# Kernel tuning notes

Hardware: AMD Instinct MI355X
Metric: run time of the kernel (lower is better)

The kernel has to match this reference:

```python
import jax
import jax.numpy as jnp
from jax import lax

D_MODEL = 1024
BATCH = 4
SEQ = 4096
DEPTH = 2
DEC_BATCH = 128
DEC_SEQ = 1
PAST_LEN = 2048
PAGE_SIZE = 128

EPS = 1e-6
D_CONV = D_MODEL // 2
CONV_W = 3
D_CHUNK = D_MODEL // 2
N_CHUNK_HEADS = 4
CHUNK_HD = D_CHUNK // N_CHUNK_HEADS
CHUNK = 128
HEAD_DIM = 64
N_HEADS = D_MODEL // HEAD_DIM
N_KV = 4
HPG = N_HEADS // N_KV
CMP_BLOCK = 32
CMP_STRIDE = 16
SEL_BLOCK = 64
TOP_N = 16
WINDOW = 512
QBLOCK = 128
ROPE_THETA = 10000.0
SCALE = HEAD_DIM ** -0.5
NEG_INF = -1e30
FORCE_BONUS = 1e4
D_FF = ((8 * D_MODEL + 2) // 3 + 255) // 256 * 256


def rmsnorm(x, g):
    xf = x.astype(jnp.float32)
    y = xf * lax.rsqrt(jnp.mean(xf * xf, axis=-1, keepdims=True) + EPS)
    return (y * g.astype(jnp.float32)).astype(x.dtype)


def rope(x, pos):
    half = HEAD_DIM // 2
    inv = ROPE_THETA ** (-jnp.arange(half, dtype=jnp.float32) * 2.0 / HEAD_DIM)
    ang = pos.astype(jnp.float32)[:, None] * inv[None, :]
    shape = (pos.shape[0],) + (1,) * (x.ndim - 3) + (HEAD_DIM,)
    cos = jnp.concatenate([jnp.cos(ang), jnp.cos(ang)], -1).reshape(shape)
    sin = jnp.concatenate([jnp.sin(ang), jnp.sin(ang)], -1).reshape(shape)
    xf = x.astype(jnp.float32)
    rot = jnp.concatenate([-xf[..., half:], xf[..., :half]], -1)
    return (xf * cos + rot * sin).astype(x.dtype)


def swiglu(x, w_in, w_out):
    a, b = jnp.split(x @ w_in, 2, axis=-1)
    return (jax.nn.silu(a) * b) @ w_out


def chunk_mix(v, w_spatial, b_spatial):
    n, t, _ = v.shape
    nch = -(-t // CHUNK)
    tp = nch * CHUNK
    vp = jnp.pad(v, ((0, 0), (0, tp - t), (0, 0))).reshape(n, nch, CHUNK, N_CHUNK_HEADS, CHUNK_HD)
    causal = jnp.tril(jnp.ones((CHUNK, CHUNK), dtype=bool))
    w = jnp.where(causal[None], w_spatial, 0)
    mixed = jnp.einsum('hts,ncshd->ncthd', w, vp) + b_spatial.T[:, :, None]
    return mixed.reshape(n, tp, D_CHUNK)[:, :t]


def conv_chunk_mixer(x, conv_hist, w_in0, conv_w, norm_v, w_spatial, b_spatial, w_out0):
    t = x.shape[1]
    h = x @ w_in0
    b_gate, c_gate, h_conv, u, v = jnp.split(
        h, [D_CONV, 2 * D_CONV, 3 * D_CONV, 3 * D_CONV + D_CHUNK], axis=-1)
    z = c_gate * h_conv
    zh = jnp.concatenate([conv_hist.astype(z.dtype), z], axis=1)
    conv = conv_w[0] * zh[:, 0:t]
    for j in range(1, CONV_W):
        conv = conv + conv_w[j] * zh[:, j:j + t]
    y_conv = b_gate * conv
    vn = rmsnorm(jax.nn.gelu(v), norm_v)
    y_chunk = jax.nn.gelu(u) * chunk_mix(vn, w_spatial, b_spatial)
    y = jnp.concatenate([y_conv, y_chunk], axis=-1) @ w_out0
    return y, zh[:, -(CONV_W - 1):], vn


def nsa_project(x, w_in1):
    n, t, _ = x.shape
    h = x @ w_in1
    q_dim = N_HEADS * HEAD_DIM
    kv_dim = 6 * N_KV * HEAD_DIM
    q = h[..., :q_dim].reshape(n, t, N_KV, HPG, HEAD_DIM)
    kv = h[..., q_dim:q_dim + kv_dim].reshape(n, t, 6, N_KV, HEAD_DIM)
    gates = jax.nn.sigmoid(h[..., q_dim + kv_dim:].astype(jnp.float32)).astype(x.dtype)
    return q, kv, gates.reshape(n, t, N_KV, HPG, 3)


def compress(k, pe, w):
    n, l, g, d = k.shape
    nseg = -(-l // CMP_STRIDE)
    kp = jnp.pad(k, ((0, 0), (0, nseg * CMP_STRIDE - l), (0, 0), (0, 0)))
    seg = kp.reshape(n, nseg, CMP_STRIDE, g, d)
    r = CMP_BLOCK // CMP_STRIDE
    nc = nseg - r + 1
    blocks = jnp.concatenate([seg[:, i:i + nc] for i in range(r)], axis=2)
    return jnp.einsum('nclgd,lde->ncge', blocks + pe[:, None, :], w)


def nsa_core(q, q_rot, qpos, ck, cv, fetch, wk, wv, wpos, gates, key_len):
    b, nq = q.shape[0], q.shape[1]
    nc = ck.shape[1]
    t = qpos[:, None]
    s = jnp.einsum('bqghd,bngd->bghqn', q, ck).astype(jnp.float32) * SCALE
    cvalid = (jnp.arange(nc) * CMP_STRIDE + CMP_BLOCK - 1)[None, :] <= t
    p_cmp = jnp.where(cvalid, jax.nn.softmax(jnp.where(cvalid, s, NEG_INF), axis=-1), 0.0)
    o_cmp = jnp.einsum('bghqn,bngd->bqghd', p_cmp.astype(cv.dtype), cv)
    ns = -(-key_len // SEL_BLOCK)
    cstart = jnp.arange(nc) * CMP_STRIDE
    sstart = jnp.arange(ns) * SEL_BLOCK
    overlap = ((cstart[:, None] < sstart[None, :] + SEL_BLOCK)
               & (cstart[:, None] + CMP_BLOCK > sstart[None, :])).astype(jnp.float32)
    imp = jnp.einsum('bghqn,nj->bgqj', p_cmp, overlap)
    cur = (qpos // SEL_BLOCK)[:, None]
    jj = jnp.arange(ns)[None, :]
    forced = (jj == 0) | (jj == cur) | (jj == cur - 1)
    svalid = sstart[None, :] <= t
    score = jnp.where(svalid, imp + jnp.where(forced, FORCE_BONUS, 0.0), NEG_INF)
    _, idx = lax.top_k(score, min(TOP_N, ns))
    kpos = (idx[..., None] * SEL_BLOCK + jnp.arange(SEL_BLOCK)).reshape(b, N_KV, nq, -1)
    k_sel, v_sel = fetch(kpos)
    s = jnp.einsum('bqghd,bgqkd->bghqk', q_rot, k_sel).astype(jnp.float32) * SCALE
    smask = (kpos <= qpos[None, None, :, None])[:, :, None]
    p_slc = jax.nn.softmax(jnp.where(smask, s, NEG_INF), axis=-1)
    o_slc = jnp.einsum('bghqk,bgqkd->bqghd', p_slc.astype(v_sel.dtype), v_sel)
    s = jnp.einsum('bqghd,bwgd->bghqw', q_rot, wk).astype(jnp.float32) * SCALE
    dist = t - wpos[None, :]
    wmask = (wpos[None, :] >= 0) & (dist >= 0) & (dist < WINDOW)
    p_win = jax.nn.softmax(jnp.where(wmask, s, NEG_INF), axis=-1)
    o_win = jnp.einsum('bghqw,bwgd->bqghd', p_win.astype(wv.dtype), wv)
    o = gates[..., 0:1] * o_cmp + gates[..., 1:2] * o_slc + gates[..., 2:3] * o_win
    return o.reshape(b, nq, N_HEADS * HEAD_DIM)


def nsa_prompt(x, w_in1, pe_cmp, w_cmp, w_out1):
    n, t, _ = x.shape
    pos = jnp.arange(t)
    q, kv, gates = nsa_project(x, w_in1)
    q_rot = rope(q, pos)
    k_cmp, v_cmp = kv[:, :, 0], kv[:, :, 1]
    k_slc, v_slc = rope(kv[:, :, 2], pos), kv[:, :, 3]
    k_win, v_win = rope(kv[:, :, 4], pos), kv[:, :, 5]
    ck = compress(k_cmp, pe_cmp[0], w_cmp[0])
    cv = compress(v_cmp, pe_cmp[1], w_cmp[1])
    pad = ((0, 0), (WINDOW, 0), (0, 0), (0, 0))
    kw_pad = jnp.pad(k_win, pad)
    vw_pad = jnp.pad(v_win, pad)
    bi = jnp.arange(n)[:, None, None, None]
    gi = jnp.arange(N_KV)[None, :, None, None]

    def fetch(kpos):
        p = jnp.clip(kpos, 0, t - 1)
        return k_slc[bi, p, gi], v_slc[bi, p, gi]

    def block(i):
        qs = i * QBLOCK
        qpos = qs + jnp.arange(QBLOCK)
        wpos = qs - WINDOW + jnp.arange(WINDOW + QBLOCK)
        qb = lax.dynamic_slice_in_dim(q, qs, QBLOCK, axis=1)
        qrb = lax.dynamic_slice_in_dim(q_rot, qs, QBLOCK, axis=1)
        gb = lax.dynamic_slice_in_dim(gates, qs, QBLOCK, axis=1)
        wk = lax.dynamic_slice_in_dim(kw_pad, qs, WINDOW + QBLOCK, axis=1)
        wv = lax.dynamic_slice_in_dim(vw_pad, qs, WINDOW + QBLOCK, axis=1)
        return nsa_core(qb, qrb, qpos, ck, cv, fetch, wk, wv, wpos, gb, t)

    o = lax.map(block, jnp.arange(t // QBLOCK))
    o = jnp.moveaxis(o, 0, 1).reshape(n, t, N_HEADS * HEAD_DIM)
    y = o @ w_out1
    kv_rows = jnp.stack([k_cmp, v_cmp, k_slc, v_slc], axis=2)
    win_rows = jnp.stack([k_win, v_win], axis=2)[:, t - min(WINDOW, t):]
    return y, kv_rows, win_rows


def nsa_sample(x, cache_kv, cache_win, page_table, w_in1, pe_cmp, w_cmp, w_out1):
    n, s_len, _ = x.shape
    past_len = page_table.shape[1] * PAGE_SIZE
    wb = cache_win.shape[1]
    qpos = past_len + jnp.arange(s_len)
    q, kv, gates = nsa_project(x, w_in1)
    q_rot = rope(q, qpos)
    k_cmp, v_cmp = kv[:, :, 0], kv[:, :, 1]
    k_slc, v_slc = rope(kv[:, :, 2], qpos), kv[:, :, 3]
    k_win, v_win = rope(kv[:, :, 4], qpos), kv[:, :, 5]
    past_cmp = cache_kv[page_table, :, 0:2].reshape(n, past_len, 2, N_KV, HEAD_DIM)
    ck = compress(jnp.concatenate([past_cmp[:, :, 0], k_cmp], axis=1), pe_cmp[0], w_cmp[0])
    cv = compress(jnp.concatenate([past_cmp[:, :, 1], v_cmp], axis=1), pe_cmp[1], w_cmp[1])
    bi = jnp.arange(n)[:, None, None, None]
    gi = jnp.arange(N_KV)[None, :, None, None]

    def fetch(kpos):
        pc = jnp.clip(kpos, 0, past_len - 1)
        phys = page_table[bi, pc // PAGE_SIZE]
        off = pc % PAGE_SIZE
        kp = cache_kv[phys, off, 2, gi]
        vp = cache_kv[phys, off, 3, gi]
        pn = jnp.clip(kpos - past_len, 0, s_len - 1)
        is_past = (kpos < past_len)[..., None]
        return jnp.where(is_past, kp, k_slc[bi, pn, gi]), jnp.where(is_past, vp, v_slc[bi, pn, gi])

    wk = jnp.concatenate([cache_win[:, :, 0], k_win], axis=1)
    wv = jnp.concatenate([cache_win[:, :, 1], v_win], axis=1)
    wpos = jnp.concatenate([past_len - wb + jnp.arange(wb), qpos])
    o = nsa_core(q, q_rot, qpos, ck, cv, fetch, wk, wv, wpos, gates, past_len + s_len)
    y = o @ w_out1
    kv_rows = jnp.stack([k_cmp, v_cmp, k_slc, v_slc], axis=2)
    win_rows = jnp.stack([k_win, v_win], axis=2)
    return y, kv_rows, win_rows


def setup_inputs(seed: int = 0) -> dict:
    key = jax.random.key(seed)
    ks = jax.random.split(key, 24)
    f32 = jnp.float32

    def nrm(k, shape, scale):
        return jax.random.normal(k, shape, f32) * scale

    n_pages = PAST_LEN // PAGE_SIZE
    n_used = DEC_BATCH * n_pages
    n_phys = n_used + max(1, n_used // 4)
    page_table = jax.random.permutation(ks[0], n_phys)[:n_used].reshape(DEC_BATCH, n_pages).astype(jnp.int32)
    win_buf = min(WINDOW, PAST_LEN)
    in1_cols = N_HEADS * HEAD_DIM + 6 * N_KV * HEAD_DIM + 3 * N_HEADS
    return {
        "x_prompt": nrm(ks[1], (BATCH, SEQ, D_MODEL), 1.0),
        "x_sample": nrm(ks[2], (DEC_BATCH, DEC_SEQ, D_MODEL), 1.0),
        "state_conv": nrm(ks[3], (DEC_BATCH, CONV_W - 1, D_CONV), 1.0),
        "cache_kv": nrm(ks[4], (n_phys, PAGE_SIZE, 4, N_KV, HEAD_DIM), 1.0),
        "cache_win": nrm(ks[5], (DEC_BATCH, win_buf, 2, N_KV, HEAD_DIM), 1.0),
        "page_table": page_table,
        "norm_mix": 1.0 + nrm(ks[6], (DEPTH, D_MODEL), 0.05),
        "norm_ffn": 1.0 + nrm(ks[7], (DEPTH, D_MODEL), 0.05),
        "norm_final": 1.0 + nrm(ks[8], (D_MODEL,), 0.05),
        "w_in0": nrm(ks[9], (D_MODEL, 3 * D_CONV + 2 * D_CHUNK), D_MODEL ** -0.5),
        "conv_w": nrm(ks[10], (CONV_W, D_CONV), CONV_W ** -0.5),
        "norm_v": 1.0 + nrm(ks[11], (D_CHUNK,), 0.05),
# ... rest of the reference not shown
```

## Files before the change

### kernel.hip

```cpp
#include <hip/hip_runtime.h>
#include <cstdio>
#include <cstdint>
#include <cmath>
namespace pg8 {
#define PG8_LAS __attribute__((address_space(3)))
typedef unsigned short bf16_t;
typedef short bf16x8 __attribute__((ext_vector_type(8)));
typedef float f32x4 __attribute__((ext_vector_type(4)));
typedef unsigned u32x4 __attribute__((ext_vector_type(4)));
constexpr int BM = 256, BK = 64, HALF = 128, HTB = HALF * BK * 2  , STAGE_BYTES = 8 * HTB, NXCD = 8, WGM = 8;

__host__ __device__ __forceinline__ int lds_byte(int r, int c) { const int st = (r >> 4) * 2 + (c >> 5), rr = r & 15, cc = c & 31, ob = rr * 64 + cc * 2; return st * 1024 + (ob ^ (((ob >> 9) & 1) << 5)); }
__host__ __device__ __forceinline__ void stage_rc(int b, int& R, int& C) { const int st = b / 1024, sb = b % 1024, swz = sb ^ (((sb >> 9) & 1) << 5); R = (st >> 1) * 16 + swz / 64; C = (st & 1) * 32 + (swz % 64) / 2; }
__host__ __device__ __forceinline__ int perm32(int rho) { const int n = rho >> 4, i = rho & 15; return 8 * (i >> 2) + 4 * n + (i & 3); }

struct Unit { int pm, pn; };
struct Gemm { const bf16_t* A; const bf16_t* Bt; int M, N, K; };

struct StaticOrder {
    int nM, nN, nwg, G, c;
    __host__ __device__ void init(int M, int N, int G_, int c_) { nM = M / BM; nN = N / BM; nwg = nM * nN; G = G_; c = c_; }
    __host__ __device__ bool next(int i, Unit& u) const {
        const long L = (long)i * G + c; if (L >= nwg) return false;
        int wgid = (int)L; { const int q = nwg / NXCD, r = nwg % NXCD, xcd = wgid % NXCD, off = wgid / NXCD; wgid = (xcd < r ? xcd * (q + 1) : r * (q + 1) + (xcd - r) * q) + off; }
// ... 47 lines not shown
                for (int bj = 0; bj < 2; ++bj) { const f32x4 v0 = acc[ai][bj][m][0] * rs, v1 = acc[ai][bj][m][1] * rs;
                    u32x4 w; w.x = cvt_pk_bf16(v0[0], v0[1]); w.y = cvt_pk_bf16(v0[2], v0[3]); w.z = cvt_pk_bf16(v1[0], v1[1]); w.w = cvt_pk_bf16(v1[2], v1[3]);
                    *(u32x4*)(rowp + bj * HALF) = w;
                    if (VSS && u.pn >= 8) {
#pragma unroll
                        for (int i = 0; i < 4; ++i) { const float g0 = gelu_tanh(v0[i]), g1 = gelu_tanh(v1[i]); gs += g0 * g0 + g1 * g1; } } }
                if (VSS && u.pn >= 8) {
                    gs += __int_as_float(__builtin_amdgcn_ds_swizzle(__float_as_int(gs), 0x1F | (16 << 10)));
                    { auto rr = __builtin_amdgcn_permlane32_swap(__float_as_uint(gs), __float_as_uint(gs), false, false); gs = __uint_as_float(rr[0]) + __uint_as_float(rr[1]); }
                    if (fq == 0) VSS[(size_t)row * 8 + (u.pn - 8) * 4 + wc] = gs; } }
    }
};
struct EpiSwiGLU {
    static constexpr bool PERM = true, AFTER_DRAIN = false;
    bf16_t* O; int ldc; const float* SS;
    __device__ __forceinline__ void operator()(const f32x4 (&acc)[2][2][4][2], const Unit& u, int wr, int wc, int fr, int fq) const {
        const int row0 = u.pm * BM + wr * 64 + fr, col0 = u.pn * HALF + wc * 32 + 8 * fq;
        float rsv[2][4]; wave_row_rs(SS, u.pm * BM + wr * 64, fr, fq, rsv);
#pragma unroll
        for (int ai = 0; ai < 2; ++ai)
#pragma unroll
            for (int m = 0; m < 4; ++m) { const int row = row0 + ai * HALF + m * 16; const float rs = rsv[ai][m];
                float o[8];
#pragma unroll
                for (int n = 0; n < 2; ++n)
#pragma unroll
                    for (int i = 0; i < 4; ++i) { const float a = acc[ai][0][m][n][i] * rs, b = acc[ai][1][m][n][i] * rs;
                        const float e = __builtin_amdgcn_exp2f(-1.4426950408889634f * a); o[n * 4 + i] = a * __builtin_amdgcn_rcpf(1.0f + e) * b; }
                u32x4 w; w.x = cvt_pk_bf16(o[0], o[1]); w.y = cvt_pk_bf16(o[2], o[3]); w.z = cvt_pk_bf16(o[4], o[5]); w.w = cvt_pk_bf16(o[6], o[7]);
                *(u32x4*)(O + (size_t)row * ldc + col0) = w; }
    }
};
template <bool FIRST> struct EpiResid {
    static_assert(!FIRST, "the residual source is the bf16 stream");
    static constexpr bool PERM = true, AFTER_DRAIN = false;
    const float* xp; const float* xs; bf16_t* XB; float* SS;
    __device__ __forceinline__ void operator()(const f32x4 (&acc)[2][2][4][2], const Unit& u, int wr, int wc, int fr, int fq) const {
        const int row0 = u.pm * BM + wr * 64 + fr, col0 = u.pn * BM + wc * 32 + 8 * fq;
        bf16_t* base = XB + (size_t)row0 * 1024 + col0;
        u32x4 res[2][4][2];
#pragma unroll
        for (int ai = 0; ai < 2; ++ai)
#pragma unroll
            for (int m = 0; m < 4; ++m)
#pragma unroll
                for (int bj = 0; bj < 2; ++bj) res[ai][m][bj] = *(const u32x4*)(base + (size_t)(ai * HALF + m * 16) * 1024 + bj * HALF);
        __builtin_amdgcn_sched_barrier(0);
#pragma unroll
        for (int ai = 0; ai < 2; ++ai)
#pragma unroll
            for (int m = 0; m < 4; ++m) { const int row = row0 + ai * HALF + m * 16;
// ... 189 lines not shown
#undef PG8_WAIT_L
#undef PG8_BAR
#undef PG8_SCHED
}
}

constexpr int NWAVES = 8;
constexpr int D = 1024, SEQ = 4096, NBATCH = 4, NP = NBATCH * SEQ, NSMP = 128, MR = NP + NSMP, MP = 16640;
constexpr int N_IN0 = 2560, DFF = 2816, N_FF2 = 2 * DFF, N_IN1 = 2608, N_IN1P = 2816;
constexpr int PAST = 2048;
constexpr float RMS_EPS = 1e-6f;
constexpr float C2 = 0.125f * 1.4426950408889634f;
static_assert(pg8::ROWS_REAL == MR && pg8::ROWS_PROMPT == NP, "row constants");
constexpr size_t OFF_Y = 0, OFF_YS = 16777216, OFF_CSP = 16908288, OFF_CSS = 16912384, OFF_CVS = 17043456, OFF_KVP = 17108992, OFF_KVS = 33886208, OFF_WINP = 34017280, OFF_WINS = 35065856, OUT_TOTAL = 35131392;
constexpr size_t MiB = 1u << 20, HMiB = 1u << 19;
constexpr size_t WS_CTL = 0, CTL_ZERO_BYTES = 1 * MiB;
constexpr size_t WS_W0IN = 2 * MiB, WS_W0OUT = 7 * MiB, WS_WFI0 = 9 * MiB, WS_WFI1 = 20 * MiB, WS_WFO0 = 31 * MiB, WS_WFO1 = 36 * MiB + HMiB, WS_W1IN = 42 * MiB, WS_W1OUT = 47 * MiB + HMiB, WS_WCMP = 49 * MiB + HMiB;
constexpr size_t WS_SS = 50 * MiB, WS_CBIAS = 52 * MiB, WS_VSS = 52 * MiB + 65536, WS_G = 53 * MiB;
constexpr size_t WS_X = 64 * MiB, WS_XB = 129 * MiB, WS_H0 = 162 * MiB, WS_YC = 244 * MiB, WS_ACT = 277 * MiB, WS_H1 = 367 * MiB, WS_Q = 546 * MiB, WS_QR = 579 * MiB, WS_O = 612 * MiB;
constexpr size_t WS_CMPA = 645 * MiB, WS_KVB = 901 * MiB, WS_PQ = 949 * MiB, WS_END = 1085 * MiB;
constexpr int CMP_ROWS_S = 131072, CMP_ROWS = CMP_ROWS_S + 8192;
constexpr size_t KVB_TY = (size_t)16 * SEQ * 64;
static_assert(WS_CMPA + (size_t)CMP_ROWS_S * 1024 * 2 == WS_KVB, "the prompt k_cmp/v_cmp rows follow the sample rows");
constexpr int CW_TMO = 0, CW_BAR = 4096, CW_FLAG = 16384, CW_QUEUE = 32768;
constexpr int RING_OFF = 0, RING_BYTES = 131072;
constexpr int LDSCTL_OFF = 133120, MISC_OFF = LDSCTL_OFF + 320;
constexpr int LDS_BYTES = 147456;
static_assert(MISC_OFF + 128 <= LDS_BYTES, "LDS map");

#define GAS __attribute__((address_space(1)))
#define LAS __attribute__((address_space(3)))
typedef unsigned short bf16;
typedef unsigned u32x4 __attribute__((ext_vector_type(4)));
typedef unsigned u32x2 __attribute__((ext_vector_type(2)));
typedef float f32x4 __attribute__((ext_vector_type(4)));
typedef float f32x16 __attribute__((ext_vector_type(16)));
typedef short bf16x8 __attribute__((ext_vector_type(8)));
typedef short s16x4 __attribute__((ext_vector_type(4)));
typedef GAS unsigned gu32;
#define RLX_AGENT __ATOMIC_RELAXED, __HIP_MEMORY_SCOPE_AGENT
#define LDS_WAIT() asm volatile("s_waitcnt lgkmcnt(0)" ::: "memory")
#define VM_WAIT() asm volatile("s_waitcnt vmcnt(0)" ::: "memory")
typedef float f32x2_t __attribute__((ext_vector_type(2))); typedef __bf16 bf16x2_t __attribute__((ext_vector_type(2)));
__device__ __forceinline__ unsigned pk2(float lo, float hi) { f32x2_t v = {lo, hi}; bf16x2_t b = __builtin_convertvector(v, bf16x2_t); return __builtin_bit_cast(unsigned, b); }
__device__ __forceinline__ float bflo(unsigned w) { return __uint_as_float(w << 16); }
__device__ __forceinline__ float bfhi(unsigned w) { return __uint_as_float(w & 0xffff0000u); }
__device__ __forceinline__ float bf1(bf16 b) { return __uint_as_float((unsigned)b << 16); }
// ... 110 lines not shown
    else if ((r -= TR_IN1) < TR_OUT) { t.W = a.w_out1; t.ldw = D; t.k0 = 64 * (r / 32); t.n0 = 32 * (r % 32); t.WT = (bf16*)(ws + WS_W1OUT); t.K = D; t.drow0 = t.n0; }
    else { r -= TR_OUT; const int th = r >> 5, q = r & 31;
        t.W = a.w_cmp + (size_t)th * 1024 * 64; t.ldw = 64; t.k0 = 64 * (q >> 1); t.n0 = 32 * (q & 1); t.WT = (bf16*)(ws + WS_WCMP); t.K = 1024; t.drow0 = th * 64 + 32 * (q & 1); }
    if (t.drow1 < 0) t.drow1 = t.drow0 + 16;
}
__device__ __forceinline__ void tr_load(const TrItem& t, float (&v)[32], int lane) {
    const int n = lane & 31, kh = lane >> 5; const float* wp = t.W + (size_t)(t.k0 + kh) * t.ldw + t.n0 + (n < t.nvalid ? n : 0);
#pragma unroll
    for (int i = 0; i < 32; ++i) v[i] = wp[(size_t)(2 * i) * t.ldw];
}
__device__ __forceinline__ void tr_finish(const TrItem& t, const float (&v)[32], LAS float* scr, int lane) {
    const int n = lane & 31, kh = lane >> 5;
#pragma unroll
    for (int i = 0; i < 32; ++i) { float x = n < t.nvalid ? v[i] : 0.f; if (t.g) x *= t.g[t.k0 + 2 * i + kh]; scr[(2 * i + kh) * 33 + n] = x; }
    LDS_WAIT(); asm volatile("" ::: "memory");
    const int c = lane & 7;
#pragma unroll
    for (int j = 0; j < 4; ++j) { const int nn = (lane >> 3) + 8 * j; const LAS float* s = scr + (8 * c) * 33 + nn;
        u32x4 o; o.x = pk2(s[0 * 33], s[1 * 33]); o.y = pk2(s[2 * 33], s[3 * 33]); o.z = pk2(s[4 * 33], s[5 * 33]); o.w = pk2(s[6 * 33], s[7 * 33]);
        const int dr = nn < 16 ? t.drow0 + nn : t.drow1 + nn - 16;
        *(u32x4*)(t.WT + (size_t)dr * t.K + t.k0 + 8 * c) = o; }
    LDS_WAIT(); asm volatile("" ::: "memory");
}
constexpr int TRG_N0 = TR_IN0 + TR_FI, TRG_N1 = TR_OUT + TR_FI, TRG_N2 = TR_FO + TR_IN1 + TR_CMP, TRG_N3 = TR_FO + TR_OUT;
static_assert(TRG_N0 + TRG_N1 + TRG_N2 + TRG_N3 == TR_NITEMS, "transpose groups");
__device__ __forceinline__ int tr_group_item(int grp, int j) {
    constexpr int O_OUT0 = TR_IN0, O_FI0 = O_OUT0 + TR_OUT, O_FI1 = O_FI0 + TR_FI, O_FO0 = O_FI1 + TR_FI, O_FO1 = O_FO0 + TR_FO, O_IN1 = O_FO1 + TR_FO, O_OUT1 = O_IN1 + TR_IN1, O_CMP = O_OUT1 + TR_OUT;
    if (grp == 0) return j < TR_IN0 ? j : O_FI1 + (j - TR_IN0);
    if (grp == 1) return O_OUT0 + j;
    if (grp == 2) { if (j < TR_FO) return O_FO0 + j; j -= TR_FO; if (j < TR_IN1) return O_IN1 + j; return O_CMP + (j - TR_IN1); }
    return j < TR_FO ? O_FO1 + j : O_OUT1 + (j - TR_FO);
}
__device__ __forceinline__ void tr_run(const P0Args& a, int grp, int nitems, int wk, int nwk, LAS float* scr, int lane) {
    if (wk < nitems) {
        TrItem A, B; float va[32], vb[32];
        tr_decode(a, tr_group_item(grp, wk), A); tr_load(A, va, lane);
#pragma unroll 1
        for (int it = wk; it < nitems; it += 2 * nwk) {
            const int i1 = it + nwk; const bool h1 = i1 < nitems; tr_decode(a, tr_group_item(grp, h1 ? i1 : it), B); tr_load(B, vb, lane);
            __builtin_amdgcn_sched_barrier(0);
            tr_finish(A, va, scr, lane);
            const int i2 = it + 2 * nwk; const bool h2 = i2 < nitems; tr_decode(a, tr_group_item(grp, h2 ? i2 : it), A); tr_load(A, va, lane);
            __builtin_amdgcn_sched_barrier(0);
            if (h1) tr_finish(B, vb, scr, lane);
        }
    }
}
__device__ __forceinline__ void p0_prologue(const P0Args& a, LAS unsigned char* lds, int gw, int NGW, int wave, int lane) {
    LAS float* scr = (LAS float*)(lds + RING_OFF + wave * 16384);
    unsigned char* ws = a.ws;
    tr_run(a, 0, TRG_N0, gw, NGW, scr, lane);
// ... 125 lines not shown
#pragma unroll
    for (int k = 0; k < 8; ++k) { const float hist0 = h0p[k], hist1 = h1p[k]; h1v[k] = hist1;
        yc[k] = bgf[k] * (a.conv_w[ch + k] * hist0 + a.conv_w[512 + ch + k] * hist1 + a.conv_w[1024 + ch + k] * z0[k]);
        vn[k] = gv[k] * r * a.norm_v[ch + k]; ym[k] = gelu_t(uf[k]) * (w00 * vn[k] + b0); }
    u32x4 o; o.x = pk2(yc[0], yc[1]); o.y = pk2(yc[2], yc[3]); o.z = pk2(yc[4], yc[5]); o.w = pk2(yc[6], yc[7]);
    *(u32x4*)(a.YC + row * D + ch) = o;
    o.x = pk2(ym[0], ym[1]); o.y = pk2(ym[2], ym[3]); o.z = pk2(ym[4], ym[5]); o.w = pk2(ym[6], ym[7]);
    *(u32x4*)(a.YC + row * D + 512 + ch) = o;
    float* cs = a.out + OFF_CSS + (size_t)b * 1024 + ch;
    *(f32x4*)cs = (f32x4){h1v[0], h1v[1], h1v[2], h1v[3]}; *(f32x4*)(cs + 4) = (f32x4){h1v[4], h1v[5], h1v[6], h1v[7]};
    *(f32x4*)(cs + 512) = (f32x4){z0[0], z0[1], z0[2], z0[3]}; *(f32x4*)(cs + 516) = (f32x4){z0[4], z0[5], z0[6], z0[7]};
    float* cv = a.out + OFF_CVS + (size_t)b * 512 + ch;
    *(f32x4*)cv = (f32x4){vn[0], vn[1], vn[2], vn[3]}; *(f32x4*)(cv + 4) = (f32x4){vn[4], vn[5], vn[6], vn[7]};
}

__device__ __forceinline__ u32x2 pk4(f32x4 v, float s) { u32x2 o; o.x = pk2(v[0] * s, v[1] * s); o.y = pk2(v[2] * s, v[3] * s); return o; }

constexpr int CP_PITCH = 272, CP_TYPE = 32 * CP_PITCH, CP_BUF = 2 * CP_TYPE;
struct CmpArgs { const float* cache_kv; const int* page_table; const bf16* WCMP; float* PQ; unsigned* flags; };
__device__ __forceinline__ void cmp_sample_unit(const CmpArgs& a, int b, int half, LAS unsigned char* lds, int tid) {
    asm volatile("" : "+v"(tid));
    const int lane = tid & 63, w = __builtin_amdgcn_readfirstlane(tid >> 6), type = w >> 2, ntile = w & 3, i = lane & 31, hh = lane >> 5;
    const int row16 = tid >> 5, seg = row16 >> 1, lx = row16 & 1, chunk = tid & 31;
    const int ltype = chunk >> 4, lg = (chunk >> 2) & 3, ld0 = (chunk & 3) * 16;
    int phys[8];
#pragma unroll
    for (int p = 0; p < 8; ++p) phys[p] = __builtin_amdgcn_readfirstlane(a.page_table[b * 16 + half * 8 + p]);
    const float* gsrc0 = a.cache_kv + (size_t)(seg * 16 + lx) * 1024 + chunk * 16;
    LAS unsigned char* sdst = lds + ltype * CP_TYPE + (lg * 8 + seg) * CP_PITCH + (lx * 64 + ld0) * 2;
    const LAS unsigned char* ard = lds + type * CP_TYPE + i * CP_PITCH + 16 * hh;
    const bf16* brd = a.WCMP + (size_t)(type * 128 + ntile * 32 + i) * 1024 + 8 * hh;
    f32x16 acc[4];
    f32x4 rs[4][4];
#define CP_LOAD(SET, E, PH) do { const float* g_ = gsrc0 + ((size_t)(PH) * 128 + 2 * (E)) * 1024; _Pragma("unroll") for (int q_ = 0; q_ < 4; ++q_) rs[SET][q_] = *(const f32x4*)(g_ + 4 * q_); } while (0)
#define CP_STORE(SET, BUF) do { u32x4 o0_, o1_; o0_.x = pk2(rs[SET][0][0], rs[SET][0][1]); o0_.y = pk2(rs[SET][0][2], rs[SET][0][3]); o0_.z = pk2(rs[SET][1][0], rs[SET][1][1]); o0_.w = pk2(rs[SET][1][2], rs[SET][1][3]); \
        o1_.x = pk2(rs[SET][2][0], rs[SET][2][1]); o1_.y = pk2(rs[SET][2][2], rs[SET][2][3]); o1_.z = pk2(rs[SET][3][0], rs[SET][3][1]); o1_.w = pk2(rs[SET][3][2], rs[SET][3][3]); \
        *(LAS u32x4*)(sdst + (BUF) * CP_BUF) = o0_; *(LAS u32x4*)(sdst + (BUF) * CP_BUF + 16) = o1_; } while (0)
    CP_LOAD(0, 0, phys[0]); CP_LOAD(1, 0, phys[1]); CP_LOAD(2, 0, phys[2]); CP_LOAD(3, 0, phys[3]); CP_STORE(0, 0); CP_LOAD(0, 1, phys[0]);
    asm volatile("s_waitcnt lgkmcnt(0)" ::: "memory"); __builtin_amdgcn_s_barrier(); asm volatile("" ::: "memory");
#pragma unroll 1
    for (int ep = 0; ep < 16; ++ep) { const int e = ep & 7, pass = ep >> 3;
        bf16x8 bfr[8];
#pragma unroll
        for (int ks = 0; ks < 8; ++ks) bfr[ks] = *(const bf16x8*)(brd + e * 128 + ks * 16);
        if (e == 0) {
#pragma unroll
            for (int p = 0; p < 4; ++p)
#pragma unroll
                for (int r = 0; r < 16; ++r) acc[p][r] = 0.f; }
#pragma unroll
        for (int p = 0; p < 4; ++p) {
            if (p < 3 || ep < 15) CP_STORE((p + 1) & 3, (p + 1) & 1);
            { const int p5 = (p + 5) & 3, ep5 = ep + ((p + 5) >> 2);
              if (ep5 < 16) { int pa_ = phys[p5], pb_ = phys[4 + p5]; asm volatile("" : "+s"(pa_), "+s"(pb_));
                  const int ph = (ep5 >> 3) ? pb_ : pa_; CP_LOAD((p + 1) & 3, ep5 & 7, ph); } }
            __builtin_amdgcn_sched_barrier(0);
            { bf16x8 af[8];
#pragma unroll
              for (int ks = 0; ks < 8; ++ks) af[ks] = *(const LAS bf16x8*)(ard + (p & 1) * CP_BUF + ks * 32);
#pragma unroll
              for (int ks = 0; ks < 8; ++ks) acc[p] = MFMA32(af[ks], bfr[ks], acc[p]); }
            asm volatile("s_waitcnt lgkmcnt(0)" ::: "memory"); __builtin_amdgcn_s_barrier(); asm volatile("" ::: "memory");
        }
        if (e == 7) {
#pragma unroll
            for (int p = 0; p < 4; ++p)
#pragma unroll
                for (int r = 0; r < 16; ++r) { const int ri = crow(r, hh), g = ri >> 3, sg = ri & 7;
                    a.PQ[((size_t)((type * NSMP + b) * 4 + g) * 128 + (half * 8 + pass * 4 + p) * 8 + sg) * 256 + type * 128 + ntile * 32 + i] = acc[p][r]; } }
    }
#undef CP_LOAD
#undef CP_STORE
    asm volatile("s_waitcnt vmcnt(0) lgkmcnt(0)" ::: "memory"); __syncthreads();
    if (tid == 0) { __builtin_amdgcn_fence(__ATOMIC_RELEASE, "agent"); asm volatile("s_waitcnt vmcnt(0)" ::: "memory");
        (void)__hip_atomic_fetch_add(a.flags + 64 * b, 1u, __ATOMIC_RELAXED, __HIP_MEMORY_SCOPE_AGENT); }
}

__device__ __forceinline__ void cmp_prompt_unit(const bf16* __restrict__ KVB, const bf16* __restrict__ WCMP, float* __restrict__ PQ, int u, LAS unsigned char* lds, int tid) {
    asm volatile("" : "+v"(tid));
    const int lane = tid & 63, w = __builtin_amdgcn_readfirstlane(tid >> 6), i = lane & 31, hh = lane >> 5, ty = u >> 7;
    const bf16* ap = KVB + (size_t)(32 * u + i) * 1024 + 128 * w + 8 * hh;
    const bf16* bp = WCMP + (size_t)(128 * ty + i) * 1024 + 128 * w + 8 * hh;
    f32x16 acc[4];
#pragma unroll
// ... 163 lines not shown
    for (int k = 0; k < 8; ++k) { const int e = 4 * k;
        const f32x4 kv = (*(const f32x4*)(pk + e) + *(const f32x4*)(pk + 256 + 64 + e) + *(const f32x4*)(cb + e)) * keep;
        const f32x4 vv = (*(const f32x4*)(pv + 128 + e) + *(const f32x4*)(pv + 256 + 192 + e) + *(const f32x4*)(cb + 64 + e)) * keep;
        *(LAS u32x2*)(dk + (e >> 3) * 4096 + (e & 7) * 2) = pk4(kv, 1.0f); *(LAS u32x2*)(dv + e * 2) = pk4(vv, 1.0f); }
    __syncthreads();
}

__device__ __forceinline__ void attn_prompt_unit(const AttnArgs& a, int n, int g, int qt, LAS unsigned char* lds, int tid) {
    asm volatile("" : "+v"(tid));
    const int lane = tid & 63, w = tid >> 6, i = lane & 31, hh = lane >> 5, tau = i >> 2, h = i & 3;
    const int tb = 64 * qt + 8 * w, t = tb + tau; const size_t row = (size_t)n * SEQ + t; const int ng = n * 4 + g;
    LAS float* rowf = (LAS float*)(lds + A_ROWF) + w * 32;
    LAS float* impb = (LAS float*)(lds + A_IMP) + w * 512;
    bf16x8 qf[4];
#pragma unroll
    for (int st = 0; st < 4; ++st) qf[st] = *(const bf16x8*)(a.Q + row * D + (4 * g + h) * 64 + 16 * st + 8 * hh);
    const float g0 = a.G[row * 48 + g * 12 + h * 3 + 0], g1 = a.G[row * 48 + g * 12 + h * 3 + 1], g2 = a.G[row * 48 + g * 12 + h * 3 + 2];
    __syncthreads();
    f32x16 oa0, oa1;
    unsigned long long mlane = 0ull;
    {
        const LAS unsigned char* kp = lds + A_CK + hh * 4096 + kappa(i) * 16;
        const int cmax = t >= 31 ? ((t - 31) >> 4) : -1;
        float mref = 0.f, sum = 0.f, prevo = 0.f; bool seen = false; float wsum[8][4];
        f32x16 oc0, oc1;
#pragma unroll
        for (int r = 0; r < 16; ++r) { oc0[r] = 0.f; oc1[r] = 0.f; }
        const LAS unsigned char* vp = lds + A_CV + hh * 1024 + ((lane & 15) >> 2) * 64 + 32 * ((lane >> 4) & 1) + 8 * (lane & 3);
#pragma unroll
        for (int T = 0; T < 8; ++T) { f32x16 acc;
#pragma unroll
            for (int r = 0; r < 16; ++r) acc[r] = -mref;
            { bf16x8 kf[4];
#pragma unroll
              for (int st = 0; st < 4; ++st) kf[st] = *(const LAS bf16x8*)(kp + T * 512 + st * 8192);
              __builtin_amdgcn_sched_barrier(0);
#pragma unroll
              for (int st = 0; st < 4; ++st) acc = MFMA32(kf[st], qf[st], acc); }
            const int kb = 32 * T + 16 * hh; float tm = -1e30f;
#pragma unroll
            for (int r = 0; r < 16; ++r) { acc[r] = (kb + r) <= cmax ? acc[r] : -1e30f; tm = fmaxf(tm, acc[r]); }
            tm = xhalf_max(tm);
            const bool first = !seen && tm > -1e29f; const bool resc = first || (seen && tm > 8.0f);
            if (__any(resc)) {
                const float delta = resc ? tm : 0.f; const float alpha = (resc && !first) ? __builtin_amdgcn_exp2f(-delta) : 1.0f; mref += delta; sum *= alpha; prevo *= alpha; seen = seen || first;
#pragma unroll
                for (int r = 0; r < 16; ++r) acc[r] -= delta;
#pragma unroll
                for (int T2 = 0; T2 < 8; ++T2) if (T2 < T) {
#pragma unroll
                    for (int jl = 0; jl < 4; ++jl) wsum[T2][jl] *= alpha; }
                float fr[16]; row_factors(rowf, alpha, i, hh, fr);
#pragma unroll
// ... 311 lines not shown
    GRID_BAR();
    { WS_PTRS();
      { const int nwg = (MP / 256) * (N_IN0 / 256), fi_ = nwg - ((nwg - 1) / G) * G, first_idle = fi_ < G ? fi_ : 0;
        if (bx >= first_idle) { PHASE_IDS(); const P0Args pa{x_prompt, x_sample, norm_mix, norm_ffn, w_in0, w_out0, w_in1, pe_cmp, w_cmp, w_out1, w_ffn_in, w_ffn_out, ws};
            tr_run(pa, 1, TRG_N1, (bx - first_idle) * NWAVES + wave_p, (G - first_idle) * NWAVES, (LAS float*)(lds + RING_OFF + wave_p * 16384), lane_p); __syncthreads(); } }
      pg8::Gemm g{XB, W0IN, MP, N_IN0, D}; pg8::StaticOrder S; S.init(MP, N_IN0, G, bx);
      pg8::EpiScaleBf16 E{H0, N_IN0, SS, (float*)(ws_p + WS_VSS)};
      pg8::gemm_phase<pg8::EpiScaleBf16, pg8::StaticOrder, true, true>(lds + RING_OFF, g, S, E, fresh_tid(wave_s)); }
    GRID_BAR();
    { WS_PTRS(); const P2Args pa{H0, YC, conv_w, norm_v, w_spatial, b_spatial, state_conv, (const float*)(ws_p + WS_VSS), out};
      PHASE_IDS();
      for (int u = vcu; u < 512; u += G) p2_unit(pa, u, lds, tid_p);
      for (int b = gw_p; b < NSMP; b += NGW) p2_sample_row(pa, b, lane_p);
      if (gw_p >= NGW - 2) { const int type = gw_p - (NGW - 2); const float* cp = (const float*)(ws_p + WS_CBIAS + 4096) + (size_t)type * 32 * 64 + lane_p; float s = 0.f;
#pragma unroll
          for (int c = 0; c < 32; ++c) s += cp[c * 64];
          CB[type * 64 + lane_p] = s; } }
    GRID_BAR();
    { WS_PTRS(); pg8::Gemm g{YC, W0OUT, NP, D, D}; pg8::StaticOrder S; S.init(NP, D, G, bx);
      pg8::EpiResid<false> E{nullptr, nullptr, XB, SS};
      pg8::gemm_phase<pg8::EpiResid<false>, pg8::StaticOrder, true, true>(lds + RING_OFF, g, S, E, fresh_tid(wave_s));
      PHASE_IDS(); __syncthreads();
#pragma unroll 1
      for (int u2 = vcu; u2 < 128; u2 += G) skinny_resid<false>(YC, W0OUT, D, nullptr, XB, SS, u2, lds, tid_p); }
    GRID_BAR();
    { WS_PTRS();
      { const int nwg = (MP / 256) * (N_FF2 / 256), fi_ = nwg - ((nwg - 1) / G) * G, first_idle = fi_ < G ? fi_ : 0;
        if (bx >= first_idle) { PHASE_IDS(); const P0Args pa{x_prompt, x_sample, norm_mix, norm_ffn, w_in0, w_out0, w_in1, pe_cmp, w_cmp, w_out1, w_ffn_in, w_ffn_out, ws};
            tr_run(pa, 2, TRG_N2, (bx - first_idle) * NWAVES + wave_p, (G - first_idle) * NWAVES, (LAS float*)(lds + RING_OFF + wave_p * 16384), lane_p); __syncthreads(); } }
      pg8::Gemm g{XB, WFI0, MP, N_FF2, D}; pg8::StaticOrder S; S.init(MP, N_FF2, G, bx);
      pg8::EpiSwiGLU E{ACT, DFF, SS};
      pg8::gemm_phase<pg8::EpiSwiGLU, pg8::StaticOrder, true, true>(lds + RING_OFF, g, S, E, fresh_tid(wave_s)); }
    GRID_BAR();
    { WS_PTRS(); pg8::Gemm g{ACT, WFO0, NP, D, DFF}; pg8::StaticOrder S; S.init(NP, D, G, bx);
      pg8::EpiResid<false> E{nullptr, nullptr, XB, SS};
      pg8::gemm_phase<pg8::EpiResid<false>, pg8::StaticOrder, true, true>(lds + RING_OFF, g, S, E, fresh_tid(wave_s));
      PHASE_IDS(); __syncthreads();
#pragma unroll 1
      for (int u2 = vcu; u2 < 128; u2 += G) skinny_resid<false>(ACT, WFO0, DFF, nullptr, XB, SS, u2, lds, tid_p); }
    GRID_BAR();
    { WS_PTRS();
      { const int nwg = (MP / 256) * (N_IN1P / 256), fi_ = nwg - ((nwg - 1) / G) * G, first_idle = fi_ < G ? fi_ : 0;
        if (bx >= first_idle) { PHASE_IDS(); const P0Args pa{x_prompt, x_sample, norm_mix, norm_ffn, w_in0, w_out0, w_in1, pe_cmp, w_cmp, w_out1, w_ffn_in, w_ffn_out, ws};
            tr_run(pa, 3, TRG_N3, (bx - first_idle) * NWAVES + wave_p, (G - first_idle) * NWAVES, (LAS float*)(lds + RING_OFF + wave_p * 16384), lane_p); __syncthreads(); } }
      pg8::Gemm g{XB, W1IN, MP, N_IN1P, D}; pg8::StaticOrder S; S.init(MP, N_IN1P, G, bx);
      pg8::EpiNsa E{SS, Qb, QRb, KVB, GT, out, OFF_KVP, OFF_KVS, OFF_WINP, OFF_WINS, KVB_TY, C2};
      pg8::gemm_phase<pg8::EpiNsa, pg8::StaticOrder, true, true>(lds + RING_OFF, g, S, E, fresh_tid(wave_s)); }
    GRID_BAR();
    { WS_PTRS(); PHASE_IDS();
#pragma unroll 1
      for (int u = vcu; u < 256; u += G) cmp_prompt_unit(KVB, WCMP, PQ, u, lds, tid_p); }
    GRID_BAR();
    { WS_PTRS(); const AttnArgs pa{Qb, QRb, KVB, PQ, CB, GT, Ob}; PHASE_IDS();
      unsigned* flags = (unsigned*)(ws_p + WS_CTL) + CW_FLAG;
      const SmpArgs sa{Qb, QRb, PQ, CB, GT, cache_kv, cache_win, page_table, out, Ob, flags};
      const CmpArgs ca{cache_kv, page_table, WCMP, PQ, flags};
      { int last_ng = -1; const int ccls = vcu % 3; const bool sown = ((vcu / 3) & 1) == 0;
        unsigned* qctr = (unsigned*)(ws_p + WS_CTL) + CW_QUEUE;
        const int NJ = 3 * ((G / 3) / 2) + (((G / 3) & 1) ? (G % 3) : 0), NT = NJ * ((NSMP * 4 + G - 1) / G);
#pragma unroll 1
      for (int step = 0; step < 6; ++step) {
          if (step == ccls) {
#pragma unroll 1
              for (int u = vcu; u < 2 * NSMP; u += G) cmp_sample_unit(ca, u >> 1, u & 1, lds + A_RING, fresh_tid(wave_s)); }
          if ((step == 3 && sown) || step == 5) { int k = 0;
#pragma unroll 1
              for (;;) { int it;
                  if (step == 3) { it = vcu + k * G; ++k; if (it >= NSMP * 4) break; }
                  else { __syncthreads(); if (threadIdx.x == 0) MISC[24] = __hip_atomic_fetch_add(qctr, 1u, __ATOMIC_RELAXED, __HIP_MEMORY_SCOPE_AGENT); __syncthreads();
                      const int t = (int)MISC[24]; if (t >= NT) break;
                      const int j = t % NJ, v = 6 * (j / 3) + 3 + (j % 3); it = v + G * (t / NJ); if (it >= NSMP * 4) continue; }
                  attn_sample_item(sa, it >> 2, it & 3, lds, fresh_tid(wave_s)); } }
          if (step < 4) {
#pragma unroll 1
              for (int idx = vcu + step * G; idx < 1024; idx += 4 * G) { int ng, qt;
                  if (G == 256) { const int k2 = idx >> 8, v = idx & 255, s = v & 15; ng = v >> 4; qt = k2 == 0 ? s : k2 == 1 ? 31 - s : k2 == 2 ? 32 + s : 63 - s; }
                  else { ng = idx >> 6; qt = idx & 63; }
                  if (ng != last_ng) { attn_build_ckcv(pa, ng, lds, fresh_tid(wave_s)); last_ng = ng; }
                  attn_prompt_unit(pa, ng >> 2, ng & 3, qt, lds, fresh_tid(wave_s)); } } } } }
    GRID_BAR();
    { WS_PTRS(); pg8::Gemm g{Ob, W1OUT, NP, D, D}; pg8::StaticOrder S; S.init(NP, D, G, bx);
      pg8::EpiResid<false> E{nullptr, nullptr, XB, SS};
      pg8::gemm_phase<pg8::EpiResid<false>, pg8::StaticOrder, true, true>(lds + RING_OFF, g, S, E, fresh_tid(wave_s));
      PHASE_IDS(); __syncthreads();
#pragma unroll 1
      for (int u2 = vcu; u2 < 128; u2 += G) skinny_resid<false>(Ob, W1OUT, D, nullptr, XB, SS, u2, lds, tid_p); }
    GRID_BAR();
    { WS_PTRS(); pg8::Gemm g{XB, WFI1, MP, N_FF2, D}; pg8::StaticOrder S; S.init(MP, N_FF2, G, bx);
      pg8::EpiSwiGLU E{ACT, DFF, SS};
      pg8::gemm_phase<pg8::EpiSwiGLU, pg8::StaticOrder, true, true>(lds + RING_OFF, g, S, E, fresh_tid(wave_s)); }
    GRID_BAR();
    { WS_PTRS(); pg8::Gemm g{ACT, WFO1, NP, D, DFF}; pg8::StaticOrder S; S.init(NP, D, G, bx);
      pg8::EpiResid<false> E{nullptr, nullptr, XB, SS};
      pg8::gemm_phase<pg8::EpiResid<false>, pg8::StaticOrder, true, true>(lds + RING_OFF, g, S, E, fresh_tid(wave_s));
      PHASE_IDS(); __syncthreads();
#pragma unroll 1
      for (int u2 = vcu; u2 < 128; u2 += G) skinny_resid<false>(ACT, WFO1, DFF, nullptr, XB, SS, u2, lds, tid_p); }
    GRID_BAR();
    { WS_PTRS(); PHASE_IDS();
// ... 32 lines not shown
```

Measured before the change: 1.414 ms.

## Rebalance NSA phase scheduling, restructure cmp_sample pipeline, skip masked cmp tiles, simplify SwiGLU

Several unrelated changes land together. The SwiGLU epilogue folds the rms scale into one exp argument and one product. The layer-1 FFN-in weight transpose is split into two groups that run on idle workgroups after the layer-0 output and FFN-out skinny residual phases. The compressed-sample kernel now uses two register sets with narrower loads, keeps the B fragments across passes and interleaves MFMAs with loads. Prompt attention skips fully masked compressed tiles, and the atomic work queue for sample attention is replaced by a static class assignment. These aim to cut idle time and redundant work, but the static assignment may load-balance worse than the dynamic queue.

```diff
diff --git a/kernel.hip b/kernel.hip
--- a/kernel.hip
+++ b/kernel.hip
@@ -93,11 +93,12 @@
 #pragma unroll
             for (int m = 0; m < 4; ++m) { const int row = row0 + ai * HALF + m * 16; const float rs = rsv[ai][m];
                 float o[8];
+                const float rs2 = -1.4426950408889634f * rs, rq = rs * rs;
 #pragma unroll
                 for (int n = 0; n < 2; ++n)
 #pragma unroll
-                    for (int i = 0; i < 4; ++i) { const float a = acc[ai][0][m][n][i] * rs, b = acc[ai][1][m][n][i] * rs;
-                        const float e = __builtin_amdgcn_exp2f(-1.4426950408889634f * a); o[n * 4 + i] = a * __builtin_amdgcn_rcpf(1.0f + e) * b; }
+                    for (int i = 0; i < 4; ++i) { const float a = acc[ai][0][m][n][i], b = acc[ai][1][m][n][i];
+                        const float e = __builtin_amdgcn_exp2f(a * rs2); o[n * 4 + i] = (a * b) * (rq * __builtin_amdgcn_rcpf(1.0f + e)); }
                 u32x4 w; w.x = cvt_pk_bf16(o[0], o[1]); w.y = cvt_pk_bf16(o[2], o[3]); w.z = cvt_pk_bf16(o[4], o[5]); w.w = cvt_pk_bf16(o[6], o[7]);
                 *(u32x4*)(O + (size_t)row * ldc + col0) = w; }
     }
@@ -333,7 +334,7 @@
 constexpr int CMP_ROWS_S = 131072, CMP_ROWS = CMP_ROWS_S + 8192;
 constexpr size_t KVB_TY = (size_t)16 * SEQ * 64;
 static_assert(WS_CMPA + (size_t)CMP_ROWS_S * 1024 * 2 == WS_KVB, "the prompt k_cmp/v_cmp rows follow the sample rows");
-constexpr int CW_TMO = 0, CW_BAR = 4096, CW_FLAG = 16384, CW_QUEUE = 32768;
+constexpr int CW_TMO = 0, CW_BAR = 4096, CW_FLAG = 16384;
 constexpr int RING_OFF = 0, RING_BYTES = 131072;
 constexpr int LDSCTL_OFF = 133120, MISC_OFF = LDSCTL_OFF + 320;
 constexpr int LDS_BYTES = 147456;
@@ -490,11 +491,13 @@
         *(u32x4*)(t.WT + (size_t)dr * t.K + t.k0 + 8 * c) = o; }
     LDS_WAIT(); asm volatile("" ::: "memory");
 }
-constexpr int TRG_N0 = TR_IN0 + TR_FI, TRG_N1 = TR_OUT + TR_FI, TRG_N2 = TR_FO + TR_IN1 + TR_CMP, TRG_N3 = TR_FO + TR_OUT;
-static_assert(TRG_N0 + TRG_N1 + TRG_N2 + TRG_N3 == TR_NITEMS, "transpose groups");
+constexpr int TRG_N0 = TR_IN0, TRG_N1 = TR_OUT + TR_FI, TRG_N2 = TR_FO + TR_IN1 + TR_CMP, TRG_N3 = TR_FO + TR_OUT, TRG_N4 = TR_FI / 2, TRG_N5 = TR_FI - TRG_N4;
+static_assert(TRG_N0 + TRG_N1 + TRG_N2 + TRG_N3 + TRG_N4 + TRG_N5 == TR_NITEMS, "transpose groups");
 __device__ __forceinline__ int tr_group_item(int grp, int j) {
     constexpr int O_OUT0 = TR_IN0, O_FI0 = O_OUT0 + TR_OUT, O_FI1 = O_FI0 + TR_FI, O_FO0 = O_FI1 + TR_FI, O_FO1 = O_FO0 + TR_FO, O_IN1 = O_FO1 + TR_FO, O_OUT1 = O_IN1 + TR_IN1, O_CMP = O_OUT1 + TR_OUT;
-    if (grp == 0) return j < TR_IN0 ? j : O_FI1 + (j - TR_IN0);
+    if (grp == 0) return j;
+    if (grp == 4) return O_FI1 + j;
+    if (grp == 5) return O_FI1 + TRG_N4 + j;
     if (grp == 1) return O_OUT0 + j;
     if (grp == 2) { if (j < TR_FO) return O_FO0 + j; j -= TR_FO; if (j < TR_IN1) return O_IN1 + j; return O_CMP + (j - TR_IN1); }
     return j < TR_FO ? O_FO1 + j : O_OUT1 + (j - TR_FO);
@@ -666,27 +669,25 @@
     asm volatile("" : "+v"(tid));
     const int lane = tid & 63, w = __builtin_amdgcn_readfirstlane(tid >> 6), type = w >> 2, ntile = w & 3, i = lane & 31, hh = lane >> 5;
     const int row16 = tid >> 5, seg = row16 >> 1, lx = row16 & 1, chunk = tid & 31;
-    const int ltype = chunk >> 4, lg = (chunk >> 2) & 3, ld0 = (chunk & 3) * 16;
     int phys[8];
 #pragma unroll
     for (int p = 0; p < 8; ++p) phys[p] = __builtin_amdgcn_readfirstlane(a.page_table[b * 16 + half * 8 + p]);
-    const float* gsrc0 = a.cache_kv + (size_t)(seg * 16 + lx) * 1024 + chunk * 16;
-    LAS unsigned char* sdst = lds + ltype * CP_TYPE + (lg * 8 + seg) * CP_PITCH + (lx * 64 + ld0) * 2;
+    const float* gsrc0 = a.cache_kv + (size_t)(seg * 16 + lx) * 1024 + chunk * 4;
+    LAS unsigned char* sdst = lds + ((chunk >> 4) * 8 + seg) * CP_PITCH + (lx * 64 + (chunk & 15) * 4) * 2;
     const LAS unsigned char* ard = lds + type * CP_TYPE + i * CP_PITCH + 16 * hh;
     const bf16* brd = a.WCMP + (size_t)(type * 128 + ntile * 32 + i) * 1024 + 8 * hh;
     f32x16 acc[4];
-    f32x4 rs[4][4];
-#define CP_LOAD(SET, E, PH) do { const float* g_ = gsrc0 + ((size_t)(PH) * 128 + 2 * (E)) * 1024; _Pragma("unroll") for (int q_ = 0; q_ < 4; ++q_) rs[SET][q_] = *(const f32x4*)(g_ + 4 * q_); } while (0)
-#define CP_STORE(SET, BUF) do { u32x4 o0_, o1_; o0_.x = pk2(rs[SET][0][0], rs[SET][0][1]); o0_.y = pk2(rs[SET][0][2], rs[SET][0][3]); o0_.z = pk2(rs[SET][1][0], rs[SET][1][1]); o0_.w = pk2(rs[SET][1][2], rs[SET][1][3]); \
-        o1_.x = pk2(rs[SET][2][0], rs[SET][2][1]); o1_.y = pk2(rs[SET][2][2], rs[SET][2][3]); o1_.z = pk2(rs[SET][3][0], rs[SET][3][1]); o1_.w = pk2(rs[SET][3][2], rs[SET][3][3]); \
-        *(LAS u32x4*)(sdst + (BUF) * CP_BUF) = o0_; *(LAS u32x4*)(sdst + (BUF) * CP_BUF + 16) = o1_; } while (0)
-    CP_LOAD(0, 0, phys[0]); CP_LOAD(1, 0, phys[1]); CP_LOAD(2, 0, phys[2]); CP_LOAD(3, 0, phys[3]); CP_STORE(0, 0); CP_LOAD(0, 1, phys[0]);
+    f32x4 rs[2][4];
+#define CP_LOAD(SET, E, PH) do { const float* g_ = gsrc0 + ((size_t)(PH) * 128 + 2 * (E)) * 1024; _Pragma("unroll") for (int q_ = 0; q_ < 4; ++q_) rs[SET][q_] = *(const f32x4*)(g_ + 128 * q_); } while (0)
+#define CP_STORE(SET, BUF) do { _Pragma("unroll") for (int q_ = 0; q_ < 4; ++q_) { u32x2 o_; o_.x = pk2(rs[SET][q_][0], rs[SET][q_][1]); o_.y = pk2(rs[SET][q_][2], rs[SET][q_][3]); \
+        *(LAS u32x2*)(sdst + (BUF) * CP_BUF + (q_ >> 1) * CP_TYPE + (q_ & 1) * 16 * CP_PITCH) = o_; } } while (0)
+    CP_LOAD(0, 0, phys[0]); CP_STORE(0, 0); CP_LOAD(1, 0, phys[1]); CP_LOAD(0, 0, phys[2]);
     asm volatile("s_waitcnt lgkmcnt(0)" ::: "memory"); __builtin_amdgcn_s_barrier(); asm volatile("" ::: "memory");
+    bf16x8 bfr[8];
+#pragma unroll
+    for (int ks = 0; ks < 8; ++ks) bfr[ks] = *(const bf16x8*)(brd + ks * 16);
 #pragma unroll 1
     for (int ep = 0; ep < 16; ++ep) { const int e = ep & 7, pass = ep >> 3;
-        bf16x8 bfr[8];
-#pragma unroll
-        for (int ks = 0; ks < 8; ++ks) bfr[ks] = *(const bf16x8*)(brd + e * 128 + ks * 16);
         if (e == 0) {
 #pragma unroll
             for (int p = 0; p < 4; ++p)
@@ -694,16 +695,22 @@
                 for (int r = 0; r < 16; ++r) acc[p][r] = 0.f; }
 #pragma unroll
         for (int p = 0; p < 4; ++p) {
-            if (p < 3 || ep < 15) CP_STORE((p + 1) & 3, (p + 1) & 1);
-            { const int p5 = (p + 5) & 3, ep5 = ep + ((p + 5) >> 2);
-              if (ep5 < 16) { int pa_ = phys[p5], pb_ = phys[4 + p5]; asm volatile("" : "+s"(pa_), "+s"(pb_));
-                  const int ph = (ep5 >> 3) ? pb_ : pa_; CP_LOAD((p + 1) & 3, ep5 & 7, ph); } }
-            __builtin_amdgcn_sched_barrier(0);
-            { bf16x8 af[8];
-#pragma unroll
-              for (int ks = 0; ks < 8; ++ks) af[ks] = *(const LAS bf16x8*)(ard + (p & 1) * CP_BUF + ks * 32);
-#pragma unroll
-              for (int ks = 0; ks < 8; ++ks) acc[p] = MFMA32(af[ks], bfr[ks], acc[p]); }
+#pragma unroll
+            for (int kh = 0; kh < 2; ++kh) { bf16x8 af[4];
+#pragma unroll
+              for (int ks = 0; ks < 4; ++ks) af[ks] = *(const LAS bf16x8*)(ard + (p & 1) * CP_BUF + (4 * kh + ks) * 32);
+#pragma unroll
+              for (int ks = 0; ks < 4; ++ks) acc[p] = MFMA32(af[ks], bfr[4 * kh + ks], acc[p]);
+              __builtin_amdgcn_sched_barrier(0); }
+            if (p == 3) { const int en = (ep + 1) & 7;
+#pragma unroll
+                for (int ks = 0; ks < 8; ++ks) bfr[ks] = *(const bf16x8*)(brd + en * 128 + ks * 16);
+                __builtin_amdgcn_sched_barrier(0); }
+            if (p < 3 || ep < 15) CP_STORE((p + 1) & 1, (p + 1) & 1);
+            { const int p5 = (p + 3) & 3, ep5 = ep + ((p + 3) >> 2);
+              { const int ec = ep5 < 16 ? ep5 : 15;
+                int pa_ = phys[p5], pb_ = phys[4 + p5]; asm volatile("" : "+s"(pa_), "+s"(pb_));
+                const int ph = (ec >> 3) ? pb_ : pa_; CP_LOAD((p + 1) & 1, ec & 7, ph); } }
             asm volatile("s_waitcnt lgkmcnt(0)" ::: "memory"); __builtin_amdgcn_s_barrier(); asm volatile("" ::: "memory");
         }
         if (e == 7) {
@@ -913,13 +920,17 @@
     {
         const LAS unsigned char* kp = lds + A_CK + hh * 4096 + kappa(i) * 16;
         const int cmax = t >= 31 ? ((t - 31) >> 4) : -1;
+        const int cw = __builtin_amdgcn_readfirstlane((tb + 7) >= 31 ? ((tb + 7 - 31) >> 4) : -1);
         float mref = 0.f, sum = 0.f, prevo = 0.f; bool seen = false; float wsum[8][4];
         f32x16 oc0, oc1;
 #pragma unroll
         for (int r = 0; r < 16; ++r) { oc0[r] = 0.f; oc1[r] = 0.f; }
         const LAS unsigned char* vp = lds + A_CV + hh * 1024 + ((lane & 15) >> 2) * 64 + 32 * ((lane >> 4) & 1) + 8 * (lane & 3);
 #pragma unroll
-        for (int T = 0; T < 8; ++T) { f32x16 acc;
+        for (int T = 0; T < 8; ++T) if (32 * T > cw) {
+#pragma unroll
+            for (int jl = 0; jl < 4; ++jl) wsum[T][jl] = 0.f; }
+          else { f32x16 acc;
 #pragma unroll
             for (int r = 0; r < 16; ++r) acc[r] = -mref;
             { bf16x8 kf[4];
@@ -1277,7 +1288,10 @@
       pg8::gemm_phase<pg8::EpiResid<false>, pg8::StaticOrder, true, true>(lds + RING_OFF, g, S, E, fresh_tid(wave_s));
       PHASE_IDS(); __syncthreads();
 #pragma unroll 1
-      for (int u2 = vcu; u2 < 128; u2 += G) skinny_resid<false>(YC, W0OUT, D, nullptr, XB, SS, u2, lds, tid_p); }
+      for (int u2 = vcu; u2 < 128; u2 += G) skinny_resid<false>(YC, W0OUT, D, nullptr, XB, SS, u2, lds, tid_p);
+      { const int first = G > 128 ? 128 : 0;
+        if (vcu >= first) { const P0Args pa{x_prompt, x_sample, norm_mix, norm_ffn, w_in0, w_out0, w_in1, pe_cmp, w_cmp, w_out1, w_ffn_in, w_ffn_out, ws};
+            tr_run(pa, 4, TRG_N4, (vcu - first) * NWAVES + wave_p, (G - first) * NWAVES, (LAS float*)(lds + RING_OFF + wave_p * 16384), lane_p); } } }
     GRID_BAR();
     { WS_PTRS();
       { const int nwg = (MP / 256) * (N_FF2 / 256), fi_ = nwg - ((nwg - 1) / G) * G, first_idle = fi_ < G ? fi_ : 0;
@@ -1292,7 +1306,10 @@
       pg8::gemm_phase<pg8::EpiResid<false>, pg8::StaticOrder, true, true>(lds + RING_OFF, g, S, E, fresh_tid(wave_s));
       PHASE_IDS(); __syncthreads();
 #pragma unroll 1
-      for (int u2 = vcu; u2 < 128; u2 += G) skinny_resid<false>(ACT, WFO0, DFF, nullptr, XB, SS, u2, lds, tid_p); }
+      for (int u2 = vcu; u2 < 128; u2 += G) skinny_resid<false>(ACT, WFO0, DFF, nullptr, XB, SS, u2, lds, tid_p);
+      { const int first = G > 128 ? 128 : 0;
+        if (vcu >= first) { const P0Args pa{x_prompt, x_sample, norm_mix, norm_ffn, w_in0, w_out0, w_in1, pe_cmp, w_cmp, w_out1, w_ffn_in, w_ffn_out, ws};
+            tr_run(pa, 5, TRG_N5, (vcu - first) * NWAVES + wave_p, (G - first) * NWAVES, (LAS float*)(lds + RING_OFF + wave_p * 16384), lane_p); } } }
     GRID_BAR();
     { WS_PTRS();
       { const int nwg = (MP / 256) * (N_IN1P / 256), fi_ = nwg - ((nwg - 1) / G) * G, first_idle = fi_ < G ? fi_ : 0;
@@ -1310,26 +1327,19 @@
       unsigned* flags = (unsigned*)(ws_p + WS_CTL) + CW_FLAG;
       const SmpArgs sa{Qb, QRb, PQ, CB, GT, cache_kv, cache_win, page_table, out, Ob, flags};
       const CmpArgs ca{cache_kv, page_table, WCMP, PQ, flags};
-      { int last_ng = -1; const int ccls = vcu % 3; const bool sown = ((vcu / 3) & 1) == 0;
-        unsigned* qctr = (unsigned*)(ws_p + WS_CTL) + CW_QUEUE;
-        const int NJ = 3 * ((G / 3) / 2) + (((G / 3) & 1) ? (G % 3) : 0), NT = NJ * ((NSMP * 4 + G - 1) / G);
-#pragma unroll 1
-      for (int step = 0; step < 6; ++step) {
+      { int last_ng = -1; const int ccls = vcu % 4, bq = (vcu >> 2) & 3, scls = (bq & 1) ? 4 : (bq == 0 && ccls <= 2) ? 2 : 3;
+#pragma unroll 1
+      for (int step = 0; step < 5; ++step) {
           if (step == ccls) {
 #pragma unroll 1
               for (int u = vcu; u < 2 * NSMP; u += G) cmp_sample_unit(ca, u >> 1, u & 1, lds + A_RING, fresh_tid(wave_s)); }
-          if ((step == 3 && sown) || step == 5) { int k = 0;
-#pragma unroll 1
-              for (;;) { int it;
-                  if (step == 3) { it = vcu + k * G; ++k; if (it >= NSMP * 4) break; }
-                  else { __syncthreads(); if (threadIdx.x == 0) MISC[24] = __hip_atomic_fetch_add(qctr, 1u, __ATOMIC_RELAXED, __HIP_MEMORY_SCOPE_AGENT); __syncthreads();
-                      const int t = (int)MISC[24]; if (t >= NT) break;
-                      const int j = t % NJ, v = 6 * (j / 3) + 3 + (j % 3); it = v + G * (t / NJ); if (it >= NSMP * 4) continue; }
-                  attn_sample_item(sa, it >> 2, it & 3, lds, fresh_tid(wave_s)); } }
+          if (step == scls) {
+#pragma unroll 1
+              for (int it = vcu; it < NSMP * 4; it += G) attn_sample_item(sa, it >> 2, it & 3, lds, fresh_tid(wave_s)); }
           if (step < 4) {
 #pragma unroll 1
               for (int idx = vcu + step * G; idx < 1024; idx += 4 * G) { int ng, qt;
-                  if (G == 256) { const int k2 = idx >> 8, v = idx & 255, s = v & 15; ng = v >> 4; qt = k2 == 0 ? s : k2 == 1 ? 31 - s : k2 == 2 ? 32 + s : 63 - s; }
+                  if (G == 256) { const int k = idx >> 8, v = idx & 255, s = v & 15; ng = v >> 4; qt = k == 0 ? s : k == 1 ? 31 - s : k == 2 ? 32 + s : 63 - s; }
                   else { ng = idx >> 6; qt = idx & 63; }
                   if (ng != last_ng) { attn_build_ckcv(pa, ng, lds, fresh_tid(wave_s)); last_ng = ng; }
                   attn_prompt_unit(pa, ng >> 2, ng & 3, qt, lds, fresh_tid(wave_s)); } } } } }
```

Result: faster. 1.382 ms (-2.3%).
